# Performance work log

Hardware: AMD Instinct MI355X
Metric: run time of the kernel (lower is better)

## Reference

```python
import math
import jax, jax.numpy as jnp
from jax import lax
import numpy as np

D_MODEL = 1024
BATCH = 8
SEQ = 4096
DEPTH = 4

CTX_LEN = 256
GRID_W = 64
HEAD_DIM = 64
A_HEADS = 8
A_KV_HEADS = 2
A_GROUP = A_HEADS // A_KV_HEADS
A_WINDOW = 128
A_BLOCK = 128
B_HEADS = 4
NA_ROWS = 8
NA_COLS = 16
NA_QCOLS = 16
C_HEADS = 4
C_Q_RANK = 256
C_KV_RANK = 128
C_NOPE = 64
C_ROPE = 32
C_V = 64
C_BLOCK = 128
MIX_WIDTH = A_HEADS * HEAD_DIM + B_HEADS * HEAD_DIM + C_HEADS * C_V
IN_WIDTHS = (A_HEADS * HEAD_DIM, A_KV_HEADS * HEAD_DIM, A_KV_HEADS * HEAD_DIM,
             B_HEADS * HEAD_DIM, B_HEADS * HEAD_DIM, B_HEADS * HEAD_DIM,
             C_Q_RANK, C_KV_RANK, C_ROPE)
IN_WIDTH = (A_HEADS + 2 * A_KV_HEADS + 3 * B_HEADS) * HEAD_DIM + C_Q_RANK + C_KV_RANK + C_ROPE
D_FF = 4 * D_MODEL
N_MOD = 6
ROPE_BASE = 10000.0
EPS = 1e-6
NEG_INF = -1e30


def rmsnorm(x, g):
    xf = x.astype(jnp.float32)
    y = xf * lax.rsqrt(jnp.mean(jnp.square(xf), axis=-1, keepdims=True) + EPS)
    return (y * g.astype(jnp.float32)).astype(x.dtype)


def modulate(h, shift, scale):
    return h * (1 + scale) + shift


def split_cols(p):
    outs, off = [], 0
    for w in IN_WIDTHS:
        outs.append(p[..., off:off + w])
        off += w
    return outs


def split_heads(t, h):
    return t.reshape(*t.shape[:-1], h, t.shape[-1] // h)


def rope_1d(x, pos):
    half = x.shape[-1] // 2
    freqs = ROPE_BASE ** (-jnp.arange(half, dtype=jnp.float32) / half)
    ang = pos.astype(jnp.float32)[:, None] * freqs
    cos = jnp.cos(ang)[:, None, :].astype(x.dtype)
    sin = jnp.sin(ang)[:, None, :].astype(x.dtype)
    x1, x2 = x[..., :half], x[..., half:]
    return jnp.concatenate([x1 * cos - x2 * sin, x1 * sin + x2 * cos], axis=-1)


def axial_rope(x, row, col):
    n = x.shape[-1] // 2
    return jnp.concatenate([rope_1d(x[..., :n], row), rope_1d(x[..., n:], col)], axis=-1)


def joint_softmax(parts, sink=None):
    parts = [p.astype(jnp.float32) for p in parts]
    m = parts[0].max(axis=-1, keepdims=True)
    for p in parts[1:]:
        m = jnp.maximum(m, p.max(axis=-1, keepdims=True))
    if sink is not None:
        sink = sink.astype(jnp.float32)
        m = jnp.maximum(m, sink)
    exps = [jnp.exp(p - m) for p in parts]
    denom = exps[0].sum(axis=-1, keepdims=True)
    for e in exps[1:]:
        denom = denom + e.sum(axis=-1, keepdims=True)
    if sink is not None:
        denom = denom + jnp.exp(sink - m)
    return [e / denom for e in exps]


def dense_attention(q, k, v, sink=None):
    scale = q.shape[-1] ** -0.5
    s = jnp.einsum('bqhd,bkhd->bhqk', q, k) * scale
    (p,) = joint_softmax([s], None if sink is None else sink[:, None, None])
    return jnp.einsum('bhqk,bkhd->bqhd', p.astype(v.dtype), v)


def windowed_gqa(q, k, v, k_ctx, v_ctx, sink):
    B, S, _, d = q.shape
    nb = S // A_BLOCK
    qb = q.reshape(B, nb, A_BLOCK, A_KV_HEADS, A_GROUP, d)
    pad = ((0, 0), (A_BLOCK, A_BLOCK), (0, 0), (0, 0))

    def band(t):
        tb = jnp.pad(t, pad).reshape(B, nb + 2, A_BLOCK, A_KV_HEADS, d)
        return jnp.concatenate([tb[:, :-2], tb[:, 1:-1], tb[:, 2:]], axis=2)

    kb, vb = band(k), band(v)
    qi = np.arange(A_BLOCK)[:, None]
    ks = np.arange(3 * A_BLOCK)[None, :]
    rel = ks - A_BLOCK - qi
    kpos = (np.arange(nb)[:, None, None] - 1) * A_BLOCK + ks[None]
    mask = (np.abs(rel)[None] <= A_WINDOW) & (kpos >= 0) & (kpos < S)
    scale = d ** -0.5
    s_loc = jnp.einsum('bnqkgd,bnskd->bnkgqs', qb, kb) * scale
    s_loc = jnp.where(mask[None, :, None, None], s_loc.astype(jnp.float32), NEG_INF)
    s_ctx = jnp.einsum('bnqkgd,bckd->bnkgqc', qb, k_ctx) * scale
    p_loc, p_ctx = joint_softmax([s_loc, s_ctx], sink.reshape(A_KV_HEADS, A_GROUP)[:, :, None, None])
    o = (jnp.einsum('bnkgqs,bnskd->bnqkgd', p_loc.astype(v.dtype), vb)
         + jnp.einsum('bnkgqc,bckd->bnqkgd', p_ctx.astype(v.dtype), v_ctx))
    return o.reshape(B, S, A_HEADS * d)


def na_layout(rows):
    kr, kc = min(NA_ROWS, rows), NA_COLS
    qr, qc = math.gcd(rows, NA_ROWS), NA_QCOLS
    krb, kcb = min(qr - 1 + kr, rows), min(qc - 1 + kc, GRID_W)
    nrb, ncb = rows // qr, GRID_W // qc
    q_r = np.arange(nrb)[:, None] * qr + np.arange(qr)[None, :]
    q_c = np.arange(ncb)[:, None] * qc + np.arange(qc)[None, :]
    w_r = np.clip(q_r - kr // 2, 0, rows - kr)
    w_c = np.clip(q_c - kc // 2, 0, GRID_W - kc)
    k_r = np.minimum(w_r[:, 0], rows - krb)[:, None] + np.arange(krb)[None, :]
    k_c = np.minimum(w_c[:, 0], GRID_W - kcb)[:, None] + np.arange(kcb)[None, :]
    qr6 = q_r[:, None, :, None, None, None]
    qc6 = q_c[None, :, None, :, None, None]
    wr6 = w_r[:, None, :, None, None, None]
    wc6 = w_c[None, :, None, :, None, None]
    kr6 = k_r[:, None, None, None, :, None]
    kc6 = k_c[None, :, None, None, None, :]
    shape6 = (nrb, ncb, qr, qc, krb, kcb)

    def flat(a):
        return np.broadcast_to(a, shape6).reshape(nrb, ncb, qr * qc, krb * kcb)

    mask = flat((kr6 >= wr6) & (kr6 < wr6 + kr) & (kc6 >= wc6) & (kc6 < wc6 + kc))
    d_r = flat(np.clip(kr6 - qr6, 1 - NA_ROWS, NA_ROWS - 1) + NA_ROWS - 1)
    d_c = flat(np.clip(kc6 - qc6, 1 - NA_COLS, NA_COLS - 1) + NA_COLS - 1)
    key_tok = (k_r[:, None, :, None] * GRID_W + k_c[None, :, None, :]).reshape(nrb, ncb, krb * kcb)
    return qr, qc, nrb, ncb, mask, d_r, d_c, key_tok


def neighbourhood_attention(q, k, v, k_ctx, v_ctx, rpb):
    B, S, H, d = q.shape
    rows = S // GRID_W
    qr, qc, nrb, ncb, mask, d_r, d_c, key_tok = na_layout(rows)
    qb = q.reshape(B, nrb, qr, ncb, qc, H, d).transpose(0, 1, 3, 2, 4, 5, 6).reshape(B, nrb, ncb, qr * qc, H, d)
    kg = k[:, key_tok]
    vg = v[:, key_tok]
    scale = d ** -0.5
    bias = rpb[:, d_r, d_c].transpose(1, 2, 0, 3, 4)
    s_loc = jnp.einsum('bijqhd,bijkhd->bijhqk', qb, kg) * scale
    s_loc = jnp.where(mask[:, :, None], s_loc.astype(jnp.float32) + bias.astype(jnp.float32), NEG_INF)
    s_ctx = jnp.einsum('bijqhd,bchd->bijhqc', qb, k_ctx) * scale
    p_loc, p_ctx = joint_softmax([s_loc, s_ctx])
    o = (jnp.einsum('bijhqk,bijkhd->bijqhd', p_loc.astype(v.dtype), vg)
         + jnp.einsum('bijhqc,bchd->bijqhd', p_ctx.astype(v.dtype), v_ctx))
    o = o.reshape(B, nrb, ncb, qr, qc, H, d).transpose(0, 1, 3, 2, 4, 5, 6)
    return o.reshape(B, S, H * d)


def mla_q(cq, g, w_uq):
    q = split_heads(rmsnorm(cq, g) @ w_uq, C_HEADS)
    return q[..., :C_NOPE], q[..., C_NOPE:]


def mla_kv(ckv, g, w_ukv):
    kv = split_heads(rmsnorm(ckv, g) @ w_ukv, C_HEADS)
    return kv[..., :C_NOPE], kv[..., C_NOPE:]


def mla_latent(q_nope, q_rope, k_nope, k_rope, v, kn_ctx, kr_ctx, v_ctx):
    B, S, H, _ = q_nope.shape
    kn_all = jnp.concatenate([k_nope, kn_ctx], axis=1)
    kr_all = jnp.concatenate([k_rope, kr_ctx], axis=1)
    v_all = jnp.concatenate([v, v_ctx], axis=1)
    scale = (C_NOPE + C_ROPE) ** -0.5
    nb = S // C_BLOCK

    def block(args):
        qn, qp = args
        s = jnp.einsum('bqhd,bkhd->bhqk', qn, kn_all) + jnp.einsum('bqhr,bkr->bhqk', qp, kr_all)
        (p,) = joint_softmax([s * scale])
        return jnp.einsum('bhqk,bkhd->bqhd', p.astype(v_all.dtype), v_all)

    def to_blocks(t):
        return jnp.moveaxis(t.reshape(B, nb, C_BLOCK, *t.shape[2:]), 1, 0)

    o = lax.map(block, (to_blocks(q_nope), to_blocks(q_rope)))
    return jnp.moveaxis(o, 0, 1).reshape(B, S, H * C_V)


def sq_relu_mlp(h, w1, w2):
    return jnp.square(jax.nn.relu(h @ w1)) @ w2


def setup_inputs(seed: int = 0) -> dict:
    key = jax.random.key(seed)
    ks = jax.random.split(key, 19)

    def nrm(k, shape, s):
        return jax.random.normal(k, shape, jnp.float32) * s

    def gain(k, shape):
        return 1.0 + 0.1 * jax.random.normal(k, shape, jnp.float32)

    return {
        'x': nrm(ks[0], (BATCH, SEQ, D_MODEL), 1.0),
        'c': nrm(ks[1], (BATCH, D_MODEL), 1.0),
        'ctx': nrm(ks[2], (BATCH, CTX_LEN, D_MODEL), 1.0),
        'c_ctx': nrm(ks[3], (D_MODEL,), 1.0),
        'w_ada': nrm(ks[4], (DEPTH, D_MODEL, N_MOD * D_MODEL), 0.5 * D_MODEL ** -0.5),
        'b_ada': nrm(ks[5], (DEPTH, N_MOD * D_MODEL), 0.02),
        'norm1_g': gain(ks[6], (DEPTH, D_MODEL)),
        'norm2_g': gain(ks[7], (DEPTH, D_MODEL)),
        'w_in': nrm(ks[8], (DEPTH, D_MODEL, IN_WIDTH), D_MODEL ** -0.5),
        'attn_sink': nrm(ks[9], (DEPTH, A_HEADS), 0.5),
        'na_rpb': nrm(ks[10], (DEPTH, B_HEADS, 2 * NA_ROWS - 1, 2 * NA_COLS - 1), 0.2),
        'mla_q_norm_g': gain(ks[11], (DEPTH, C_Q_RANK)),
        'mla_w_uq': nrm(ks[12], (DEPTH, C_Q_RANK, C_HEADS * (C_NOPE + C_ROPE)), C_Q_RANK ** -0.5),
        'mla_kv_norm_g': gain(ks[13], (DEPTH, C_KV_RANK)),
        'mla_w_ukv': nrm(ks[14], (DEPTH, C_KV_RANK, C_HEADS * (C_NOPE + C_V)), C_KV_RANK ** -0.5),
        'w_out': nrm(ks[15], (DEPTH, MIX_WIDTH, D_MODEL), MIX_WIDTH ** -0.5),
        'w_mlp_in': nrm(ks[16], (DEPTH, D_MODEL, D_FF), D_MODEL ** -0.5),
        'w_mlp_out': nrm(ks[17], (DEPTH, D_FF, D_MODEL), D_FF ** -0.5),
        'final_norm_g': gain(ks[18], (D_MODEL,)),
    }


def reference(x, c, ctx, c_ctx, w_ada, b_ada, norm1_g, norm2_g, w_in, attn_sink, na_rpb,
              mla_q_norm_g, mla_w_uq, mla_kv_norm_g, mla_w_ukv, w_out, w_mlp_in, w_mlp_out,
              final_norm_g):
    B, S, _ = x.shape
    C = ctx.shape[1]
    tok = jnp.arange(S)
    row, col = tok // GRID_W, tok % GRID_W
    silu_c = jax.nn.silu(c)
    silu_cc = jax.nn.silu(c_ctx)
    for l in range(DEPTH):
        last = l == DEPTH - 1
        mod_x = jnp.split((silu_c @ w_ada[l] + b_ada[l])[:, None, :], N_MOD, axis=-1)
        mod_c = jnp.split(silu_cc @ w_ada[l] + b_ada[l], N_MOD, axis=-1)

        hx = modulate(rmsnorm(x, norm1_g[l]), mod_x[0], mod_x[1])
        hc = modulate(rmsnorm(ctx, norm1_g[l]), mod_c[0], mod_c[1])
        xa_q, xa_k, xa_v, xb_q, xb_k, xb_v, xc_q, xc_kv, xc_kr = split_cols(hx @ w_in[l])
        ca_q, ca_k, ca_v, cb_q, cb_k, cb_v, cc_q, cc_kv, cc_kr = split_cols(hc @ w_in[l])

# ... rest of the reference not shown
```

## Files before the change

### kernel.hip

```cpp
#include <hip/hip_runtime.h>
#include <hip/hip_cooperative_groups.h>
#include <cstdio>
#include <cstdint>
namespace cg = cooperative_groups;
namespace pg8 {
#define PG8_LAS __attribute__((address_space(3)))
typedef unsigned short bf16_t;
typedef short bf16x8 __attribute__((ext_vector_type(8)));
typedef float f32x4 __attribute__((ext_vector_type(4)));
typedef unsigned u32x4 __attribute__((ext_vector_type(4)));
constexpr int BM = 256, BK = 64, HALF = 128, HTB = HALF * BK * 2  , STAGE_BYTES = 8 * HTB, NXCD = 8, WGM = 8;

__host__ __device__ __forceinline__ int lds_byte(int r, int c) { const int st = (r >> 4) * 2 + (c >> 5), rr = r & 15, cc = c & 31, ob = rr * 64 + cc * 2; return st * 1024 + (ob ^ (((ob >> 9) & 1) << 5)); }
__host__ __device__ __forceinline__ void stage_rc(int b, int& R, int& C) { const int st = b / 1024, sb = b % 1024, swz = sb ^ (((sb >> 9) & 1) << 5); R = (st >> 1) * 16 + swz / 64; C = (st & 1) * 32 + (swz % 64) / 2; }
__host__ __device__ __forceinline__ int perm32(int rho) { const int n = rho >> 4, i = rho & 15; return 8 * (i >> 2) + 4 * n + (i & 3); }

struct Unit { int pm, pn; };
struct Gemm { const bf16_t* A; const bf16_t* Bt; int M, N, K; };

struct StaticOrder {
    int nM, nN, nwg, G, c;
    __host__ __device__ void init(int M, int N, int G_, int c_) { nM = M / BM; nN = N / BM; nwg = nM * nN; G = G_; c = c_; }
    __host__ __device__ bool next(int i, Unit& u) const {
        const long L = (long)i * G + c; if (L >= nwg) return false;
// ... 7 lines not shown

__device__ __forceinline__ unsigned cvt_pk_bf16(float lo, float hi) { unsigned r; asm volatile("v_cvt_pk_bf16_f32 %0, %1, %2" : "=v"(r) : "v"(lo), "v"(hi)); return r; }
template <class Epi, class Sched, bool ALIGN_EPI = false, bool SP2 = false>
__device__ __forceinline__ void gemm_phase(PG8_LAS unsigned char* lds, const Gemm g, const Sched& S, const Epi& E, const int tid) {
    const int wid = __builtin_amdgcn_readfirstlane(tid >> 6), lane = tid & 63, wr = wid >> 2, wc = wid & 3, fr = lane & 15, fq = lane >> 4;
    const int K = g.K, nt = K / BK;
    unsigned voffA[2], voffB[2];
#pragma unroll
    for (int i = 0; i < 2; ++i) { int R, C; stage_rc(tid * 16 + i * 8192, R, C); const int Rb = Epi::PERM ? ((R & ~31) + perm32(R & 31)) : R;
        voffA[i] = (unsigned)(R * K + C) * 2u; voffB[i] = (unsigned)(Rb * K + C) * 2u; }
    const size_t kstep = (size_t)(BK * 2);
    const size_t hstep = (size_t)HALF * K * 2;
    const size_t tstep = 2 * hstep;
    const unsigned ldsw = (unsigned)wid * 1024u;
    const int aoff = lds_byte(wr * 64 + fr, fq * 8), boff = lds_byte(wc * 32 + fr, fq * 8);
#define PG8_SA(b, h) (((b) * 2 + (h)) * HTB)
#define PG8_SB(b, h) ((4 + (b) * 2 + (h)) * HTB)
#define PG8_STAGE(bufoff, gbase, voff) do { _Pragma("unroll") for (int _i = 0; _i < 2; ++_i) \
        __builtin_amdgcn_global_load_lds((const unsigned*)((const char*)(gbase) + (voff)[_i]), (PG8_LAS unsigned*)(lds + (bufoff) + ldsw + _i * 8192), 16, 0, 0); } while (0)
#define PG8_LDA(dst, b, h) do { _Pragma("unroll") for (int m = 0; m < 4; ++m) _Pragma("unroll") for (int k = 0; k < 2; ++k) dst[m][k] = *(const PG8_LAS bf16x8*)(lds + PG8_SA(b, h) + aoff + m * 2048 + k * 1024); } while (0)
#define PG8_LDB(dst, b, h) do { _Pragma("unroll") for (int n = 0; n < 2; ++n) _Pragma("unroll") for (int k = 0; k < 2; ++k) dst[n][k] = *(const PG8_LAS bf16x8*)(lds + PG8_SB(b, h) + boff + n * 2048 + k * 1024); } while (0)
#define PG8_MMA(ai, bj, At, Bt) do { __builtin_amdgcn_s_setprio(1); _Pragma("unroll") for (int m = 0; m < 4; ++m) _Pragma("unroll") for (int n = 0; n < 2; ++n) _Pragma("unroll") for (int k = 0; k < 2; ++k) \
        acc[ai][bj][m][n] = __builtin_amdgcn_mfma_f32_16x16x32_bf16(Bt[n][k], At[m][k], acc[ai][bj][m][n], 0, 0, 0); __builtin_amdgcn_s_setprio(0); } while (0)
#define PG8_WAIT_V(n) asm volatile("s_waitcnt vmcnt(" #n ")" ::: "memory")
#define PG8_WAIT_L(n) asm volatile("s_waitcnt lgkmcnt(" #n ")" ::: "memory")
#define PG8_BAR __builtin_amdgcn_s_barrier()
#define PG8_SCHED __builtin_amdgcn_sched_barrier(0)
    Unit cur, nxt; int ui = 0;
    if (!S.next(0, cur)) return;
    f32x4 acc[2][2][4][2];
#pragma unroll
    for (int a = 0; a < 2; ++a)
#pragma unroll
        for (int b = 0; b < 2; ++b)
#pragma unroll
            for (int m = 0; m < 4; ++m)
#pragma unroll
                for (int n = 0; n < 2; ++n) acc[a][b][m][n] = (f32x4){0.f, 0.f, 0.f, 0.f};
    bf16x8 At[4][2], B0[2][2], B1[2][2];
    const char* cA = (const char*)g.A + (size_t)cur.pm * tstep; const char* cB = (const char*)g.Bt + (size_t)cur.pn * tstep;
    S.a_ready(cur);
    if constexpr (SP2) {
        PG8_STAGE(PG8_SB(0, 0), cB, voffB); PG8_STAGE(PG8_SB(0, 1), cB + hstep, voffB); PG8_STAGE(PG8_SA(0, 0), cA, voffA); PG8_STAGE(PG8_SA(0, 1), cA + hstep, voffA);
        if (wr == 1) PG8_BAR;
        PG8_WAIT_V(2); PG8_BAR;
        PG8_STAGE(PG8_SB(1, 0), cB + kstep, voffB); PG8_STAGE(PG8_SA(1, 0), cA + kstep, voffA); PG8_STAGE(PG8_SB(1, 1), cB + hstep + kstep, voffB);
        PG8_WAIT_V(6); PG8_BAR;
    } else {
        PG8_STAGE(PG8_SB(0, 0), cB, voffB); PG8_STAGE(PG8_SA(0, 0), cA, voffA); PG8_STAGE(PG8_SB(0, 1), cB + hstep, voffB); PG8_STAGE(PG8_SA(0, 1), cA + hstep, voffA);
        if (wr == 1) PG8_BAR;
        PG8_WAIT_V(4); PG8_BAR;
        PG8_STAGE(PG8_SB(1, 0), cB + kstep, voffB); PG8_STAGE(PG8_SA(1, 0), cA + kstep, voffA); PG8_STAGE(PG8_SB(1, 1), cB + hstep + kstep, voffB);
        PG8_WAIT_V(6); PG8_BAR;
    }
    for (;;) {
        const bool has_next = S.next(ui + 1, nxt);
        const char* nA = has_next ? (const char*)g.A + (size_t)nxt.pm * tstep : cA; const char* nB = has_next ? (const char*)g.Bt + (size_t)nxt.pn * tstep : cB;
        for (int t = 0; t < nt; t += 2) {
            const bool last = (t == nt - 2);
            const char* a1 = cA + (size_t)(t + 1) * kstep;
            const char* a2 = last ? nA : cA + (size_t)(t + 2) * kstep; const char* b2 = last ? nB : cB + (size_t)(t + 2) * kstep;
            const char* a3 = a2 + kstep; const char* b3 = b2 + kstep;
            if (last && has_next) S.a_ready(nxt);
            if constexpr (SP2) {
            PG8_LDB(B0, 0, 0); PG8_LDB(B1, 0, 1); PG8_SCHED; PG8_LDA(At, 0, 0); PG8_STAGE(PG8_SA(1, 1), a1 + hstep, voffA);
            PG8_WAIT_V(8); PG8_WAIT_L(0); PG8_BAR; PG8_MMA(0, 0, At, B0); PG8_MMA(0, 1, At, B1); PG8_BAR; PG8_SCHED;
            PG8_LDA(At, 0, 1); PG8_STAGE(PG8_SB(0, 0), b2, voffB); PG8_STAGE(PG8_SB(0, 1), b2 + hstep, voffB); PG8_STAGE(PG8_SA(0, 0), a2, voffA);
            PG8_WAIT_V(8); PG8_WAIT_L(0); PG8_BAR; PG8_MMA(1, 0, At, B0); PG8_MMA(1, 1, At, B1); PG8_BAR; PG8_SCHED;
            PG8_LDB(B0, 1, 0); PG8_LDB(B1, 1, 1); PG8_SCHED; PG8_LDA(At, 1, 0); PG8_STAGE(PG8_SA(0, 1), a2 + hstep, voffA);
            PG8_WAIT_V(8); PG8_WAIT_L(0); PG8_BAR; PG8_MMA(0, 0, At, B0); PG8_MMA(0, 1, At, B1); PG8_BAR; PG8_SCHED;
            PG8_LDA(At, 1, 1); PG8_STAGE(PG8_SB(1, 0), b3, voffB); PG8_STAGE(PG8_SB(1, 1), b3 + hstep, voffB); PG8_STAGE(PG8_SA(1, 0), a3, voffA);
            PG8_WAIT_V(8); PG8_WAIT_L(0); PG8_BAR; PG8_MMA(1, 0, At, B0); PG8_MMA(1, 1, At, B1); PG8_BAR; PG8_SCHED;
            } else {
            PG8_LDB(B0, 0, 0); PG8_SCHED; PG8_LDA(At, 0, 0); PG8_STAGE(PG8_SA(1, 1), a1 + hstep, voffA);
            PG8_WAIT_L(8); PG8_BAR; PG8_WAIT_L(0); PG8_MMA(0, 0, At, B0); PG8_BAR; PG8_SCHED;
            PG8_LDB(B1, 0, 1); PG8_STAGE(PG8_SB(0, 0), b2, voffB);
            PG8_BAR; PG8_WAIT_L(0); PG8_MMA(0, 1, At, B1); PG8_BAR;
            PG8_LDA(At, 0, 1); PG8_STAGE(PG8_SA(0, 0), a2, voffA);
            PG8_BAR; PG8_WAIT_L(0); PG8_MMA(1, 0, At, B0); PG8_BAR; PG8_SCHED;
            PG8_STAGE(PG8_SB(0, 1), b2 + hstep, voffB);
            PG8_WAIT_V(6); PG8_BAR; PG8_MMA(1, 1, At, B1); PG8_BAR;
            PG8_LDB(B0, 1, 0); PG8_SCHED; PG8_LDA(At, 1, 0); PG8_STAGE(PG8_SA(0, 1), a2 + hstep, voffA);
            PG8_WAIT_L(8); PG8_BAR; PG8_WAIT_L(0); PG8_MMA(0, 0, At, B0); PG8_BAR; PG8_SCHED;
            PG8_LDB(B1, 1, 1); PG8_STAGE(PG8_SB(1, 0), b3, voffB);
            PG8_BAR; PG8_WAIT_L(0); PG8_MMA(0, 1, At, B1); PG8_BAR;
            PG8_LDA(At, 1, 1); PG8_STAGE(PG8_SA(1, 0), a3, voffA);
            PG8_BAR; PG8_WAIT_L(0); PG8_MMA(1, 0, At, B0); PG8_BAR; PG8_SCHED;
            PG8_STAGE(PG8_SB(1, 1), b3 + hstep, voffB);
            PG8_WAIT_V(6); PG8_BAR; PG8_MMA(1, 1, At, B1); PG8_BAR;
            }
        }
        if constexpr (ALIGN_EPI) { if (wr == 0) PG8_BAR; }
        if constexpr (!Epi::AFTER_DRAIN) { E(acc, cur, wr, wc, fr, fq); S.done(cur); }
        if (!has_next) break;
#pragma unroll
        for (int a = 0; a < 2; ++a)
#pragma unroll
            for (int b = 0; b < 2; ++b)
#pragma unroll
                for (int m = 0; m < 4; ++m)
#pragma unroll
                    for (int n = 0; n < 2; ++n) acc[a][b][m][n] = (f32x4){0.f, 0.f, 0.f, 0.f};
        cur = nxt; cA = nA; cB = nB; ++ui;
        if constexpr (ALIGN_EPI) { if (wr == 1) PG8_BAR; }
    }
    PG8_WAIT_V(0);
    if constexpr (!ALIGN_EPI) { if (wr == 0) PG8_BAR; }
    PG8_BAR;
    if constexpr (Epi::AFTER_DRAIN) { E.fused(acc, cur, wr, wc, fr, fq, lds, wid, lane); S.done(cur); }
#undef PG8_SA
#undef PG8_SB
#undef PG8_STAGE
#undef PG8_LDA
#undef PG8_LDB
#undef PG8_MMA
#undef PG8_WAIT_V
#undef PG8_WAIT_L
#undef PG8_BAR
#undef PG8_SCHED
}
}

#define LAS __attribute__((address_space(3)))
#define DI __device__ __forceinline__
typedef unsigned short bf16;
typedef float f32x4 __attribute__((ext_vector_type(4)));
typedef float f32x16 __attribute__((ext_vector_type(16)));
typedef short bf16x8 __attribute__((ext_vector_type(8)));
typedef short s16x4 __attribute__((ext_vector_type(4)));
typedef unsigned u32x2 __attribute__((ext_vector_type(2)));
typedef unsigned u32x4 __attribute__((ext_vector_type(4)));
typedef float f32x2_t __attribute__((ext_vector_type(2)));
typedef __bf16 bf16x2_t __attribute__((ext_vector_type(2)));

#ifndef MK_MASK
#define MK_MASK 0x1ff
#endif
#define PH_EN(k) (((MK_MASK) >> (k)) & 1)
#ifndef MK_PER_PHASE
#define MK_PER_PHASE 0
#endif

constexpr int DM = 1024, NBATCH = 8, SEQ = 4096, DEPTH = 4, CTXL = 256, DFF = 4096;
constexpr int MX = NBATCH * SEQ, MC = NBATCH * CTXL, MT = MX + MC;
constexpr int INW = 1952, PJS = 1536;
constexpr float LOG2E = 1.4426950408889634f;
constexpr float C2A = 0.125f * LOG2E;
constexpr float C2C = 0.10206207261596575f * LOG2E;
constexpr float EPSN = 1e-6f;
constexpr int NTHR = 512;

constexpr size_t MiB = (size_t)1 << 20;
constexpr size_t WS_TAB = 0;
constexpr size_t WS_MODS = 1 * MiB;
constexpr size_t WS_SSQ = 2 * MiB;
constexpr size_t WS_XC = 4 * MiB;
constexpr size_t WS_W = 12 * MiB;
constexpr size_t WL_IN = 0, WL_OUT = 4 * MiB, WL_W1 = 6 * MiB, WL_W2 = 14 * MiB, WL_UQ = 22 * MiB, WL_UKV = 22 * MiB + 256 * 1024, WL_STRIDE = 22 * MiB + 512 * 1024;
constexpr size_t WS_HN = 102 * MiB;
constexpr size_t WS_H1 = 170 * MiB;
constexpr size_t WS_PROJ = 170 * MiB;
constexpr size_t WS_CQ = 272 * MiB;
constexpr size_t WS_CKV = 289 * MiB;
constexpr size_t WS_QM = 298 * MiB;
constexpr size_t WS_KVM = 324 * MiB;
constexpr size_t WS_KRR = 358 * MiB;
constexpr size_t WS_MIX = 362 * MiB;
constexpr size_t WS_END = 442 * MiB;
constexpr int LDS_BYTES = 131072 + 256;

DI unsigned cvtpk(float lo, float hi) { f32x2_t v = {lo, hi}; bf16x2_t b = __builtin_convertvector(v, bf16x2_t); return __builtin_bit_cast(unsigned, b); }
DI void st4bf(bf16* p, f32x4 v) { u32x2 w; w.x = cvtpk(v[0], v[1]); w.y = cvtpk(v[2], v[3]); *(u32x2*)p = w; }
DI float wave_sum(float v) {
#pragma unroll
    for (int o = 1; o < 64; o <<= 1) v += __shfl_xor(v, o);
    return v;
}
DI float fexp2(float x) { return __builtin_amdgcn_exp2f(x); }
#define LDS_WAIT() asm volatile("s_waitcnt lgkmcnt(0)" ::: "memory")

DI f32x4 rope8(f32x4 v, const float* tab  , int fq) {
    const int i0 = 4 * (fq & 1);
    const f32x4 cs = *(const f32x4*)(tab + i0), sn = *(const f32x4*)(tab + 8 + i0);
    f32x4 o;
#pragma unroll
    for (int j = 0; j < 4; ++j) { const float pr = __shfl_xor(v[j], 32); o[j] = (fq < 2) ? v[j] * cs[j] - pr * sn[j] : pr * sn[j] + v[j] * cs[j]; }
    return o;
}

struct EpiInProj {
    static constexpr bool PERM = false, AFTER_DRAIN = false;
    bf16 *proj, *cqb, *ckvb, *krr; float *ssq_q, *ssq_kv; const float *tabA, *tabC;
    DI void operator()(const f32x4 (&acc)[2][2][4][2], const pg8::Unit& u, int wr, int wc, int fr, int fq) const {
        const int pn = u.pn; const bool isx = u.pm < 128;
#pragma unroll
        for (int ai = 0; ai < 2; ++ai)
#pragma unroll
            for (int m = 0; m < 4; ++m) {
                int row = u.pm * 256 + ai * 128 + wr * 64 + m * 16 + fr;
                asm volatile("" : "+v"(row) :: "memory");
                const int tok = row & 4095, prow = tok >> 6, pcol = tok & 63;
                if (pn < 6) {
                    const bool anyrope = isx && pn <= 2;
                    f32x4 cs = {1.f, 1.f, 1.f, 1.f}, sn = {0.f, 0.f, 0.f, 0.f};
                    if (anyrope) { const int pos = (wc & 1) ? pcol : prow; cs = *(const f32x4*)(tabA + pos * 32 + 4 * fq); sn = *(const f32x4*)(tabA + pos * 32 + 16 + 4 * fq); }
#pragma unroll
                    for (int bj = 0; bj < 2; ++bj) {
                        f32x4 v0 = acc[ai][bj][m][0], v1 = acc[ai][bj][m][1];
                        if (anyrope && (pn < 2 || bj == 0)) { const f32x4 a = v0 * cs - v1 * sn, b = v0 * sn + v1 * cs; v0 = a; v1 = b; }
                        if (pn < 2 || pn == 3) { v0 *= C2A; v1 *= C2A; }
                        bf16* p = proj + (size_t)row * PJS + pn * 256 + bj * 128 + wc * 32 + 4 * fq;
                        st4bf(p, v0); st4bf(p + 16, v1);
                    }
                } else if (pn == 6) {
                    float s = 0.f;
#pragma unroll
                    for (int bj = 0; bj < 2; ++bj) {
                        const f32x4 v0 = acc[ai][bj][m][0], v1 = acc[ai][bj][m][1];
                        s += (v0[0] * v0[0] + v0[1] * v0[1]) + (v0[2] * v0[2] + v0[3] * v0[3]) + (v1[0] * v1[0] + v1[1] * v1[1]) + (v1[2] * v1[2] + v1[3] * v1[3]);
                        bf16* p = cqb + (size_t)row * 256 + bj * 128 + wc * 32 + 4 * fq;
                        st4bf(p, v0); st4bf(p + 16, v1);
                    }
                    s += __shfl_xor(s, 16); s += __shfl_xor(s, 32);
                    if (fq == 0) atomicAdd(ssq_q + row, s);
                } else {
                    {
                        const f32x4 v0 = acc[ai][0][m][0], v1 = acc[ai][0][m][1];
                        float s = (v0[0] * v0[0] + v0[1] * v0[1]) + (v0[2] * v0[2] + v0[3] * v0[3]) + (v1[0] * v1[0] + v1[1] * v1[1]) + (v1[2] * v1[2] + v1[3] * v1[3]);
                        bf16* p = ckvb + (size_t)row * 128 + wc * 32 + 4 * fq;
                        st4bf(p, v0); st4bf(p + 16, v1);
                        s += __shfl_xor(s, 16); s += __shfl_xor(s, 32);
                        if (fq == 0) atomicAdd(ssq_kv + row, s);
                    }
                    if (wc == 0) {
                        f32x4 v0 = acc[ai][1][m][0], v1 = acc[ai][1][m][1];
                        if (isx) { v0 = rope8(v0, tabC + prow * 16, fq); v1 = rope8(v1, tabC + pcol * 16, fq); }
                        bf16* p = krr + (size_t)row * 32 + 4 * fq;
                        st4bf(p, v0); st4bf(p + 16, v1);
                    }
                }
            }
    }
};

struct EpiUQ {
    static constexpr bool PERM = false, AFTER_DRAIN = false;
    bf16* qm; const float* ssq_q; const float* tabC;
    DI void operator()(const f32x4 (&acc)[2][2][4][2], const pg8::Unit& u, int wr, int wc, int fr, int fq) const {
        const int pn = u.pn; const bool isx = u.pm < 128;
#pragma unroll
        for (int ai = 0; ai < 2; ++ai)
#pragma unroll
            for (int m = 0; m < 4; ++m) {
                int row = u.pm * 256 + ai * 128 + wr * 64 + m * 16 + fr;
                asm volatile("" : "+v"(row) :: "memory");
                const int tok = row & 4095, prow = tok >> 6, pcol = tok & 63;
                const float rs = rsqrtf(ssq_q[row] * (1.0f / 256.0f) + EPSN) * C2C;
#pragma unroll
                for (int bj = 0; bj < 2; ++bj)
#pragma unroll
                    for (int n = 0; n < 2; ++n) {
                        const int col0 = pn * 256 + bj * 128 + wc * 32 + n * 16;
                        if (col0 < 384) {
                            f32x4 v = acc[ai][bj][m][n] * rs;
                            const int g6 = (col0 >> 4) % 6;
                            if (isx && g6 >= 4) v = rope8(v, tabC + (g6 == 4 ? prow : pcol) * 16, fq);
                            st4bf(qm + (size_t)row * 384 + col0 + 4 * fq, v);
                        }
                    }
            }
    }
};

struct EpiUKV {
    static constexpr bool PERM = false, AFTER_DRAIN = false;
    bf16* kvm; const float* ssq_kv;
    DI void operator()(const f32x4 (&acc)[2][2][4][2], const pg8::Unit& u, int wr, int wc, int fr, int fq) const {
#pragma unroll
        for (int ai = 0; ai < 2; ++ai)
#pragma unroll
            for (int m = 0; m < 4; ++m) {
                int row = u.pm * 256 + ai * 128 + wr * 64 + m * 16 + fr;
                asm volatile("" : "+v"(row) :: "memory");
                const float rs = rsqrtf(ssq_kv[row] * (1.0f / 128.0f) + EPSN);
#pragma unroll
                for (int bj = 0; bj < 2; ++bj)
#pragma unroll
                    for (int n = 0; n < 2; ++n) {
                        const int col0 = u.pn * 256 + bj * 128 + wc * 32 + n * 16;
                        st4bf(kvm + (size_t)row * 512 + col0 + 4 * fq, acc[ai][bj][m][n] * rs);
                    }
            }
    }
};

struct EpiRelu2 {
    static constexpr bool PERM = true, AFTER_DRAIN = false;
    bf16* H;
    DI void operator()(const f32x4 (&acc)[2][2][4][2], const pg8::Unit& u, int wr, int wc, int fr, int fq) const {
        const int row0 = u.pm * 256 + wr * 64 + fr, col0 = u.pn * 256 + wc * 32 + 8 * fq;
#pragma unroll
        for (int ai = 0; ai < 2; ++ai)
#pragma unroll
            for (int m = 0; m < 4; ++m) {
                bf16* rowp = H + (size_t)(row0 + ai * 128 + m * 16) * DFF + col0;
#pragma unroll
// ... 146 lines not shown

template <int TYPE> DI int key_row(int t, int j, int b, int nblk, int kr0, int kc0) {
    if (t < 4) return MX + b * 256 + t * 64 + j;
    const int tt = t - 4;
    if (TYPE == 0) return b * 4096 + (nblk - 1) * 128 + tt * 64 + j;
    if (TYPE == 1) { const int tr = tt / 3, tc = tt - 3 * tr; return b * 4096 + (kr0 + 4 * tr + (j >> 4)) * 64 + kc0 + 16 * tc + (j & 15); }
    return b * 4096 + tt * 64 + j;
}

template <int TYPE> DI void attn_unit(const AttnP& P, int uid, bool isctx, LAS unsigned char* lds, const int tid) {
    constexpr int DQK = TYPE == 2 ? 96 : 64, NKS = DQK / 16, KSTR = DQK * 2 + 16;
    const int lane = tid & 63, w = __builtin_amdgcn_readfirstlane(tid >> 6), r = lane & 31, h = lane >> 5;
    int b, hd, kvh = 0, qrow, nblk = 0, kr0 = 0, kc0 = 0, qr = 0, qc = 0, tb0 = 4, tb1 = 4;
    if (TYPE == 0) {
        int gp;
        if (!isctx) { b = uid >> 7; kvh = (uid >> 6) & 1; nblk = (uid >> 1) & 31; gp = uid & 1; qrow = b * 4096 + nblk * 128 + (w & 3) * 32 + r; tb0 = nblk == 0 ? 6 : 4; tb1 = nblk == 31 ? 8 : 10; }
        else { b = uid >> 3; kvh = (uid >> 2) & 1; gp = (uid >> 1) & 1; nblk = uid & 1; qrow = MX + b * 256 + nblk * 128 + (w & 3) * 32 + r; }
        hd = kvh * 4 + gp * 2 + (w >> 2);
    } else if (TYPE == 1) {
        if (!isctx) { b = uid >> 6; hd = (uid >> 4) & 3; const int ib = (uid >> 1) & 7, cp = uid & 1;
            qr = 8 * ib + 2 * (w & 3) + (r >> 4); qc = 16 * (2 * cp + (w >> 2)) + (r & 15); qrow = b * 4096 + qr * 64 + qc;
            kr0 = min(max(8 * ib - 4, 0), 48); kc0 = 16 * cp; tb1 = 16; }
        else { b = uid >> 2; hd = uid & 3; qrow = MX + b * 256 + w * 32 + r; }
    } else {
        if (!isctx) { b = uid >> 6; hd = (uid >> 4) & 3; qrow = b * 4096 + (uid & 15) * 256 + w * 32 + r; tb1 = 68; }
        else { b = uid >> 2; hd = uid & 3; qrow = MX + b * 256 + w * 32 + r; }
    }
    const int NTA = 4 + (tb1 - tb0);
    const bf16* qp; int ocol;
    if (TYPE == 0) { qp = P.proj + (size_t)qrow * PJS + hd * 64; ocol = hd * 64; }
    else if (TYPE == 1) { qp = P.proj + (size_t)qrow * PJS + 768 + hd * 64; ocol = 512 + hd * 64; }
    else { qp = P.qm + (size_t)qrow * 384 + hd * 96; ocol = 768 + hd * 64; }
    bf16x8 qf[NKS];
#pragma unroll
    for (int ks = 0; ks < NKS; ++ks) qf[ks] = *(const bf16x8*)(qp + 16 * ks + 8 * h);

    __syncthreads();
    LAS float* lbias = (LAS float*)(lds + L_B);
    if (TYPE == 1 && !isctx) { if (tid < 465) lbias[tid] = P.rpb[hd * 465 + tid] * LOG2E; }

    float m_ = -1e30f, l_ = 0.f;
    if (TYPE == 0) { m_ = P.sink[hd] * LOG2E; l_ = (h == 0) ? 1.f : 0.f; }
    f32x16 o0, o1;
#pragma unroll
    for (int i = 0; i < 16; ++i) { o0[i] = 0.f; o1[i] = 0.f; }

    u32x4 kreg, vreg, rreg = {0u, 0u, 0u, 0u};
    const int sj = tid >> 3, sc = tid & 7;
#define AT_LOAD(t) do { const int kr_ = key_row<TYPE>((t), sj, b, nblk, kr0, kc0); \
        if (TYPE == 2) { const bf16* base_ = P.kvm + (size_t)kr_ * 512 + hd * 128 + sc * 8; kreg = *(const u32x4*)base_; vreg = *(const u32x4*)(base_ + 64); \
            if (tid < 256) { const int kr2_ = key_row<TYPE>((t), tid >> 2, b, nblk, kr0, kc0); rreg = *(const u32x4*)(P.krr + (size_t)kr2_ * 32 + (tid & 3) * 8); } } \
        else { const bf16* base_ = P.proj + (size_t)kr_ * PJS + (TYPE == 0 ? 512 + kvh * 64 : 1024 + hd * 64) + sc * 8; kreg = *(const u32x4*)base_; vreg = *(const u32x4*)(base_ + (TYPE == 0 ? 128 : 256)); } } while (0)
    AT_LOAD(0);
    const int q4 = (lane & 15) >> 2, p4 = lane & 3, blk = (lane >> 4) & 1;
    const LAS unsigned char* vb = lds + L_V + (4 * h + q4) * A_VS + (16 * blk + 4 * p4) * 2;
    const LAS unsigned char* kb0 = lds + L_K + r * KSTR + 16 * h;
    const int wr_ = min(max(qr - 4, 0), 56), wc_ = min(max(qc - 8, 0), 48);
    const int qi = (w & 3) * 32 + r;

    for (int it = 0; it < NTA; ++it) {
        const int t = it < 4 ? it : it - 4 + tb0;
        __syncthreads();
        *(LAS u32x4*)(lds + L_K + sj * KSTR + sc * 16) = kreg;
        *(LAS u32x4*)(lds + L_V + sj * A_VS + sc * 16) = vreg;
        if (TYPE == 2) { if (tid < 256) *(LAS u32x4*)(lds + L_K + (tid >> 2) * KSTR + 128 + (tid & 3) * 16) = rreg; }
        __syncthreads();
        if (it + 1 < NTA) { const int tn = (it + 1) < 4 ? (it + 1) : (it + 1) - 4 + tb0; AT_LOAD(tn); }
        f32x16 p0, p1;
#pragma unroll
        for (int i = 0; i < 16; ++i) { p0[i] = 0.f; p1[i] = 0.f; }
#pragma unroll
        for (int ks = 0; ks < NKS; ++ks) {
            const bf16x8 a0 = *(const LAS bf16x8*)(kb0 + ks * 32), a1 = *(const LAS bf16x8*)(kb0 + 32 * KSTR + ks * 32);
            p0 = __builtin_amdgcn_mfma_f32_32x32x16_bf16(a0, qf[ks], p0, 0, 0, 0);
            p1 = __builtin_amdgcn_mfma_f32_32x32x16_bf16(a1, qf[ks], p1, 0, 0, 0);
        }
        if (t >= 4) {
            if (TYPE == 0) {
                const int d0 = 64 * (t - 4) - qi + 4 * h;
#pragma unroll
                for (int i = 0; i < 16; ++i) { const int e = d0 + (i & 3) + 8 * (i >> 2);
                    if ((unsigned)e > 256u) p0[i] = -1e30f;
                    if ((unsigned)(e + 32) > 256u) p1[i] = -1e30f; }
            } else if (TYPE == 1) {
                const int tt = t - 4, tr = tt / 3, tc = tt - 3 * tr;
                const int krb = kr0 + 4 * tr, kcb = kc0 + 16 * tc + 4 * h;
#pragma unroll
                for (int i = 0; i < 16; ++i) {
                    const int kc = kcb + (i & 3) + 8 * ((i >> 2) & 1);
                    const bool cv = (unsigned)(kc - wc_) < 16u;
                    const int ci = kc - qc + 15;
                    { const int kr = krb + (i >> 3); const bool v = cv && ((unsigned)(kr - wr_) < 8u); const int idx = v ? (kr - qr + 7) * 31 + ci : 0; const float bv = lbias[idx]; p0[i] = v ? p0[i] + bv : -1e30f; }
                    { const int kr = krb + 2 + (i >> 3); const bool v = cv && ((unsigned)(kr - wr_) < 8u); const int idx = v ? (kr - qr + 7) * 31 + ci : 0; const float bv = lbias[idx]; p1[i] = v ? p1[i] + bv : -1e30f; }
                }
            }
        }
        float mx = fmaxf(p0[0], p1[0]);
#pragma unroll
        for (int i = 1; i < 16; ++i) mx = fmaxf(mx, fmaxf(p0[i], p1[i]));
        mx = fmaxf(mx, __shfl_xor(mx, 32));
        const float mnew = fmaxf(m_, mx), alpha = fexp2(m_ - mnew);
        m_ = mnew;
        float ls = 0.f;
#pragma unroll
        for (int i = 0; i < 16; ++i) { p0[i] = fexp2(p0[i] - mnew); p1[i] = fexp2(p1[i] - mnew); ls += p0[i] + p1[i]; }
        l_ = l_ * alpha + ls;
#pragma unroll
        for (int i = 0; i < 16; ++i) { o0[i] *= alpha; o1[i] *= alpha; }
        bf16x8 pf[4];
#pragma unroll
        for (int s = 0; s < 4; ++s) {
            u32x4 pw;
            if (s < 2) { pw.x = cvtpk(p0[8 * s + 0], p0[8 * s + 1]); pw.y = cvtpk(p0[8 * s + 2], p0[8 * s + 3]); pw.z = cvtpk(p0[8 * s + 4], p0[8 * s + 5]); pw.w = cvtpk(p0[8 * s + 6], p0[8 * s + 7]); }
            else { const int s2 = s - 2; pw.x = cvtpk(p1[8 * s2 + 0], p1[8 * s2 + 1]); pw.y = cvtpk(p1[8 * s2 + 2], p1[8 * s2 + 3]); pw.z = cvtpk(p1[8 * s2 + 4], p1[8 * s2 + 5]); pw.w = cvtpk(p1[8 * s2 + 6], p1[8 * s2 + 7]); }
            pf[s] = __builtin_bit_cast(bf16x8, pw);
        }
#pragma unroll
        for (int s = 0; s < 4; ++s) {
#pragma unroll
            for (int c = 0; c < 2; ++c) {
                const s16x4 lo = __builtin_bit_cast(s16x4, __builtin_amdgcn_ds_read_tr16_b64_v4i16((LAS s16x4*)(vb + (16 * s) * A_VS + c * 64)));
                const s16x4 hi = __builtin_bit_cast(s16x4, __builtin_amdgcn_ds_read_tr16_b64_v4i16((LAS s16x4*)(vb + (16 * s + 8) * A_VS + c * 64)));
                const bf16x8 vf = __builtin_shufflevector(lo, hi, 0, 1, 2, 3, 4, 5, 6, 7);
                if (c == 0) o0 = __builtin_amdgcn_mfma_f32_32x32x16_bf16(vf, pf[s], o0, 0, 0, 0);
                else o1 = __builtin_amdgcn_mfma_f32_32x32x16_bf16(vf, pf[s], o1, 0, 0, 0);
            }
        }
    }
#undef AT_LOAD
    const float lt = l_ + __shfl_xor(l_, 32), inv = 1.0f / lt;
    bf16* op = P.mix + (size_t)qrow * DM + ocol + 4 * h;
#pragma unroll
    for (int g = 0; g < 4; ++g) {
        const f32x4 v0 = {o0[4 * g] * inv, o0[4 * g + 1] * inv, o0[4 * g + 2] * inv, o0[4 * g + 3] * inv};
        const f32x4 v1 = {o1[4 * g] * inv, o1[4 * g + 1] * inv, o1[4 * g + 2] * inv, o1[4 * g + 3] * inv};
        st4bf(op + 8 * g, v0); st4bf(op + 32 + 8 * g, v1);
    }
}

DI void attn_phase(const AttnP& P, bool last, LAS unsigned char* lds, const int tid) {
    const int G = gridDim.x, bx = blockIdx.x;
    const int vcu = (G % 8 == 0) ? (bx % 8) * (G / 8) + bx / 8 : bx;
    const int NU = 2048 + (last ? 0 : 128);
    for (int u = vcu; u < NU; u += G) {
        if (u < 512) attn_unit<2>(P, u, false, lds, tid);
        else if (u < 1024) attn_unit<1>(P, u - 512, false, lds, tid);
        else if (u < 2048) attn_unit<0>(P, u - 1024, false, lds, tid);
        else if (u < 2080) attn_unit<2>(P, u - 2048, true, lds, tid);
        else if (u < 2112) attn_unit<1>(P, u - 2080, true, lds, tid);
        else attn_unit<0>(P, u - 2112, true, lds, tid);
    }
}

constexpr int NPH = 2 + 8 * DEPTH;
__global__ void __launch_bounds__(NTHR) mk_fwd(Args a) {
    extern __shared__ __attribute__((aligned(16))) unsigned char lds_raw[];
    LAS unsigned char* lds = (LAS unsigned char*)lds_raw;
    const int G = gridDim.x, bx = blockIdx.x;
    const int ph_lo = a.ph_lo, ph_hi = a.ph_hi;

    for (int ph = ph_lo; ph < ph_hi; ++ph) {
        int tid = threadIdx.x; asm volatile("" : "+v"(tid));
        unsigned char* ws = a.ws; asm volatile("" : "+s"(ws));
        float* mods = (float*)(ws + WS_MODS);
        const float* tabA = (const float*)(ws + WS_TAB); const float* tabC = tabA + 2048;
        float* Xc = (float*)(ws + WS_XC);
        bf16* Hn = (bf16*)(ws + WS_HN); bf16* H1 = (bf16*)(ws + WS_H1);
        bf16* proj = (bf16*)(ws + WS_PROJ); bf16* cqb = (bf16*)(ws + WS_CQ); bf16* ckvb = (bf16*)(ws + WS_CKV);
        bf16* qm = (bf16*)(ws + WS_QM); bf16* kvm = (bf16*)(ws + WS_KVM); bf16* krr = (bf16*)(ws + WS_KRR); bf16* mix = (bf16*)(ws + WS_MIX);

        if (ph == 0) { if (PH_EN(0)) prologue(a, lds, tid); }
        else if (ph == NPH - 1) { if (PH_EN(8)) final_norm_phase(a.out, a.in[18], tid); }
        else {
            const int l = (ph - 1) >> 3, s = (ph - 1) & 7; const bool last = (l == DEPTH - 1);
            unsigned char* wb = ws + WS_W + (size_t)l * WL_STRIDE;
            const float* mods_l = mods + (size_t)l * 9 * 6144;
            float* ssq_q = (float*)(ws + WS_SSQ) + (size_t)l * 2 * MT; float* ssq_kv = ssq_q + MT;
            const float* xsrc = (l == 0) ? a.in[0] : a.out;
            const float* csrc = (l == 0) ? a.in[2] : Xc;
            if (s == 0) { if (PH_EN(1)) norm_mod_phase(xsrc, csrc, a.in[6] + l * DM, mods_l, 0, 1, Hn, MT, tid); }
            else if (s == 1) { if (PH_EN(2)) {
                pg8::Gemm g{Hn, (const bf16*)(wb + WL_IN), MT, 2048, DM}; pg8::StaticOrder S; S.init(MT, 2048, G, bx);
                EpiInProj E{proj, cqb, ckvb, krr, ssq_q, ssq_kv, tabA, tabC};
                pg8::gemm_phase<EpiInProj, pg8::StaticOrder, true, true>(lds, g, S, E, tid); }
            } else if (s == 2) { if (PH_EN(3)) {
                { int Kq = 256; asm volatile("" : "+s"(Kq)); pg8::Gemm g{cqb, (const bf16*)(wb + WL_UQ), MT, 512, Kq}; pg8::StaticOrder S; S.init(MT, 512, G, bx);
                  EpiUQ E{qm, ssq_q, tabC}; pg8::gemm_phase<EpiUQ, pg8::StaticOrder, true, true>(lds, g, S, E, tid); }
                { int Kk = 128; asm volatile("" : "+s"(Kk)); pg8::Gemm g{ckvb, (const bf16*)(wb + WL_UKV), MT, 512, Kk}; pg8::StaticOrder S; S.init(MT, 512, G, (bx + G / 2) % G);
                  EpiUKV E{kvm, ssq_kv}; pg8::gemm_phase<EpiUKV, pg8::StaticOrder, true, true>(lds, g, S, E, tid); } }
            } else if (s == 3) { if (PH_EN(4)) {
                AttnP P{proj, qm, kvm, krr, mix, a.in[9] + l * 8, a.in[10] + l * 4 * 465};
                attn_phase(P, last, lds, tid); }
            } else if (s == 4 || s == 7) { if (PH_EN(5)) {
                const int Mr = last ? MX : MT;
                const bool outp = (s == 4);
                pg8::Gemm g{outp ? mix : H1, (const bf16*)(wb + (outp ? WL_OUT : WL_W2)), Mr, DM, outp ? DM : DFF}; pg8::StaticOrder S; S.init(Mr, DM, G, bx);
                EpiResid E{(outp ? xsrc : a.out), (outp ? csrc : Xc), a.out, Xc, mods_l + (outp ? 2 : 5) * 1024};
                pg8::gemm_phase<EpiResid, pg8::StaticOrder, true, true>(lds, g, S, E, tid); }
            } else if (s == 5) { if (PH_EN(6)) norm_mod_phase(a.out, Xc, a.in[7] + l * DM, mods_l, 3, 4, Hn, last ? MX : MT, tid); }
            else if (PH_EN(7)) {
                const int Mr = last ? MX : MT;
                pg8::Gemm g{Hn, (const bf16*)(wb + WL_W1), Mr, DFF, DM}; pg8::StaticOrder S; S.init(Mr, DFF, G, bx);
                EpiRelu2 E{H1}; pg8::gemm_phase<EpiRelu2, pg8::StaticOrder, true, true>(lds, g, S, E, tid);
            }
        }
        if (ph + 1 < ph_hi) cg::this_grid().sync();
    }
}

extern "C" void kernel_launch(void* const* d_in, const int* in_sizes, int n_in, void* d_out, int out_size, void* d_ws, size_t ws_size, hipStream_t stream) {
    static int grid = 0;
    if (grid == 0) {
        if (n_in != 19 || ws_size < WS_END) { fprintf(stderr, "kernel_launch: unexpected inputs (n_in %d, ws %zu)\n", n_in, ws_size); grid = -1; return; }
        int dev = 0, cus = 0, per_cu = 0;
        hipGetDevice(&dev); hipDeviceGetAttribute(&cus, hipDeviceAttributeMultiprocessorCount, dev);
        hipFuncSetAttribute((const void*)mk_fwd, hipFuncAttributeMaxDynamicSharedMemorySize, LDS_BYTES);
        hipOccupancyMaxActiveBlocksPerMultiprocessor(&per_cu, (const void*)mk_fwd, NTHR, LDS_BYTES);
        if (per_cu < 1) { fprintf(stderr, "kernel_launch: occupancy query says %d\n", per_cu); per_cu = 1; }
        (void)hipGetLastError();
        grid = cus * 1;
    }
    if (grid < 0) return;
    Args a{};
    for (int i = 0; i < 19; ++i) a.in[i] = (const float*)d_in[i];
    a.out = (float*)d_out; a.ws = (unsigned char*)d_ws;
#if MK_PER_PHASE
    for (int ph = 0; ph < NPH; ++ph) { a.ph_lo = ph; a.ph_hi = ph + 1; hipLaunchKernelGGL(mk_fwd, dim3(grid), dim3(NTHR), LDS_BYTES, stream, a); }
#else
    a.ph_lo = 0; a.ph_hi = NPH;
    void* args[] = {&a};
    hipError_t e = hipLaunchCooperativeKernel((const void*)mk_fwd, dim3(grid), dim3(NTHR), args, LDS_BYTES, stream);
    if (e != hipSuccess) fprintf(stderr, "cooperative launch failed: %s (grid %d)\n", hipGetErrorString(e), grid);
#endif
}
```

Before: 6.931 ms.

## Replace cooperative grid sync with hierarchical per-XCD atomic barrier

Swaps cg::this_grid().sync() between phases for a custom two-level barrier. Blocks first arrive on a per-XCD counter, then one leader per XCD arrives on a top-level counter, with generation counters and a spin timeout. The goal is to cut grid-wide barrier latency across the 33 phase boundaries by reducing cross-XCD atomic contention. It adds a hipMemsetAsync before each launch, depends on reading the hardware XCC id, and risks hangs or memory-ordering bugs. An MK_DUP debug knob for repeating phases is also added but is off by default.

```diff
diff --git a/kernel.hip b/kernel.hip
--- a/kernel.hip
+++ b/kernel.hip
@@ -183,6 +183,7 @@
 
 constexpr size_t MiB = (size_t)1 << 20;
 constexpr size_t WS_TAB = 0;
+constexpr size_t WS_BAR = 65536;
 constexpr size_t WS_MODS = 1 * MiB;
 constexpr size_t WS_SSQ = 2 * MiB;
 constexpr size_t WS_XC = 4 * MiB;
@@ -635,14 +636,90 @@
     }
 }
 
+#define XB_TMO      128
+#define XB_XCNT(j)  (256  + 64 * (j))
+#define XB_XSUB(j)  (1280 + 64 * (j))
+#define XB_XGEN(j)  (2304 + 64 * (j))
+#define XB_TOP      3328
+#define XB_TOPGEN   3392
+#define XCD_BAR_WORDS 3456
+#define XB_SPIN_CAP (1u << 18)
+
+__device__ __forceinline__ unsigned xb_ld(unsigned* p)              { return __hip_atomic_load(p, __ATOMIC_RELAXED, __HIP_MEMORY_SCOPE_AGENT); }
+__device__ __forceinline__ unsigned xb_add(unsigned* p, unsigned v) { return __hip_atomic_fetch_add(p, v, __ATOMIC_RELAXED, __HIP_MEMORY_SCOPE_AGENT); }
+__device__ __forceinline__ unsigned xb_xcc_id() { return (unsigned)__builtin_amdgcn_s_getreg((3 << 11) | 20) & 0xFu; }
+#define XB_SPIN(cond, bar) do { unsigned _sp = 0; while (cond) { __builtin_amdgcn_s_sleep(1); \
+    if ((++_sp & 255u) == 0u) { if (xb_ld(&(bar)[XB_TMO])) break; if (_sp > XB_SPIN_CAP) { atomicAdd(&(bar)[XB_TMO], 1u); break; } } } } while (0)
+
+struct XcdBarrier {
+    unsigned* bar; unsigned x;
+    volatile LAS unsigned* st;
+};
+
+__device__ __forceinline__ XcdBarrier xcd_barrier_post(unsigned* bar, volatile LAS unsigned* st) {
+    XcdBarrier b; b.bar = bar; b.x = xb_xcc_id(); b.st = st;
+    if (threadIdx.x == 0) (void)xb_add(&bar[XB_XCNT(b.x)], 1u);
+    return b;
+}
+__device__ __forceinline__ void xcd_barrier_complete(unsigned* bar, unsigned x, unsigned& nloc, unsigned& nx) {
+    const unsigned G = gridDim.x * gridDim.y * gridDim.z;
+    unsigned sum, cnt, mine, sp = 0u;
+    for (;;) {
+        sum = 0u; cnt = 0u; mine = 0u;
+#pragma unroll
+        for (unsigned j = 0; j < 16; ++j) { const unsigned c = xb_ld(&bar[XB_XCNT(j)]); sum += c; cnt += (c > 0u) ? 1u : 0u; mine = (j == x) ? c : mine; }
+        if (sum == G) break;
+        __builtin_amdgcn_s_sleep(1);
+        if ((++sp & 255u) == 0u) { if (xb_ld(&bar[XB_TMO])) break; if (sp > XB_SPIN_CAP) { atomicAdd(&bar[XB_TMO], 1u); break; } }
+    }
+    nloc = mine > 0u ? mine : 1u; nx = cnt > 0u ? cnt : 1u;
+}
+
+__device__ __forceinline__ void xcd_barrier(const XcdBarrier& b) {
+    asm volatile("s_waitcnt vmcnt(0)" ::: "memory");
+    __syncthreads();
+    if (threadIdx.x == 0) {
+        unsigned* bar = b.bar;
+        __builtin_amdgcn_s_waitcnt(0);
+        unsigned nloc = b.st[0], nx = b.st[1];
+        if (nloc == 0u) { xcd_barrier_complete(bar, b.x, nloc, nx); b.st[0] = nloc; b.st[1] = nx; }
+        const unsigned old = xb_add(&bar[XB_XSUB(b.x)], 1u);
+        const unsigned gen = old / nloc;
+        if (old + 1u == (gen + 1u) * nloc) {
+            __builtin_amdgcn_fence(__ATOMIC_RELEASE, "agent");
+            asm volatile("s_waitcnt vmcnt(0)" ::: "memory");
+            const unsigned og = xb_add(&bar[XB_TOP], 1u);
+            const unsigned tg = og / nx;
+            if (og + 1u == (tg + 1u) * nx) xb_add(&bar[XB_TOPGEN], 1u);
+            else XB_SPIN(xb_ld(&bar[XB_TOPGEN]) == tg, bar);
+            __builtin_amdgcn_fence(__ATOMIC_ACQUIRE, "agent");
+            xb_add(&bar[XB_XGEN(b.x)], 1u);
+            asm volatile("s_waitcnt vmcnt(0)" ::: "memory");
+        } else {
+            XB_SPIN(xb_ld(&bar[XB_XGEN(b.x)]) == gen, bar);
+            __builtin_amdgcn_fence(__ATOMIC_ACQUIRE, "agent");
+            asm volatile("s_waitcnt vmcnt(0)" ::: "memory");
+        }
+    }
+    __syncthreads();
+}
+
 constexpr int NPH = 2 + 8 * DEPTH;
 __global__ void __launch_bounds__(NTHR) mk_fwd(Args a) {
     extern __shared__ __attribute__((aligned(16))) unsigned char lds_raw[];
     LAS unsigned char* lds = (LAS unsigned char*)lds_raw;
     const int G = gridDim.x, bx = blockIdx.x;
     const int ph_lo = a.ph_lo, ph_hi = a.ph_hi;
-
-    for (int ph = ph_lo; ph < ph_hi; ++ph) {
+    volatile LAS unsigned* bst = (volatile LAS unsigned*)(lds + 131072);
+    if (threadIdx.x < 2) bst[threadIdx.x] = 0u;
+    __syncthreads();
+    XcdBarrier xbar; xbar.bar = (unsigned*)(a.ws + WS_BAR); xbar.x = 0; xbar.st = bst;
+    if (!MK_PER_PHASE) xbar = xcd_barrier_post((unsigned*)(a.ws + WS_BAR), bst);
+
+#ifndef MK_DUP
+#define MK_DUP 0
+#endif
+    for (int ph = ph_lo, rep_ = 0; ph < ph_hi;) {
         int tid = threadIdx.x; asm volatile("" : "+v"(tid));
         unsigned char* ws = a.ws; asm volatile("" : "+s"(ws));
         float* mods = (float*)(ws + WS_MODS);
@@ -687,7 +764,9 @@
                 EpiRelu2 E{H1}; pg8::gemm_phase<EpiRelu2, pg8::StaticOrder, true, true>(lds, g, S, E, tid);
             }
         }
-        if (ph + 1 < ph_hi) cg::this_grid().sync();
+        if (MK_DUP != 0 && rep_ == 0 && ph > 0 && ph < NPH - 1 && (((MK_DUP) >> ((ph - 1) & 7)) & 1)) { rep_ = 1; __syncthreads(); continue; }
+        rep_ = 0; ++ph;
+        if (ph < ph_hi) { if (ph == 1) cg::this_grid().sync(); else xcd_barrier(xbar); }
     }
 }
 
@@ -711,6 +790,7 @@
     for (int ph = 0; ph < NPH; ++ph) { a.ph_lo = ph; a.ph_hi = ph + 1; hipLaunchKernelGGL(mk_fwd, dim3(grid), dim3(NTHR), LDS_BYTES, stream, a); }
 #else
     a.ph_lo = 0; a.ph_hi = NPH;
+    (void)hipMemsetAsync((unsigned char*)d_ws + WS_BAR, 0, 16384, stream);
     void* args[] = {&a};
     hipError_t e = hipLaunchCooperativeKernel((const void*)mk_fwd, dim3(grid), dim3(NTHR), args, LDS_BYTES, stream);
     if (e != hipSuccess) fprintf(stderr, "cooperative launch failed: %s (grid %d)\n", hipGetErrorString(e), grid);
```

Result: faster. 6.406 ms (-7.6%).
